# Kernel tuning notes

Measured on AMD Instinct MI355X. Metric: run time of the kernel, lower is better.

## Reference

```python
import math
import jax, jax.numpy as jnp
from jax import lax
import numpy as np

D_MODEL = 1024
BATCH = 32
SEQ = 256
DEPTH = 2
DEC_BATCH = 2
DEC_SEQ = 4096
PAST_LEN = 256

GRID_W = 64
D_A = 512
CONV_K = 31
CONV_PAD = (CONV_K - 1) // 2
H_B = 4
DK_B = 128
DV_B = 128
D_B = H_B * DV_B
CHUNK = 32
H_C = 4
DH_C = 64
D_C = H_C * 2 * DH_C
QBLK = 128
ROPE_BASE = 10000.0
D_FF = ((8 * D_MODEL + 3 * 256 - 1) // (3 * 256)) * 256
SPLIT_SIZES = (2 * D_A, D_B, D_B, D_B, D_B, D_B, D_C, D_C, D_C, 3 * D_MODEL)
IN_COLS = 2 * D_A + 5 * D_B + 3 * D_C + 3 * D_MODEL
N_BRANCH = 3


def rmsnorm(x, g, eps=1e-6):
    xf = x.astype(jnp.float32)
    y = xf * lax.rsqrt(jnp.mean(xf * xf, axis=-1, keepdims=True) + eps)
    return (y * g.astype(jnp.float32)).astype(x.dtype)


def layernorm(x, g, b, eps=1e-5):
    xf = x.astype(jnp.float32)
    mu = jnp.mean(xf, axis=-1, keepdims=True)
    xc = xf - mu
    y = xc * lax.rsqrt(jnp.mean(xc * xc, axis=-1, keepdims=True) + eps)
    return (y * g.astype(jnp.float32) + b.astype(jnp.float32)).astype(x.dtype)


def axial_rope(n):
    rows = n // GRID_W
    row = jnp.broadcast_to(jnp.arange(rows)[:, None], (rows, GRID_W)).reshape(-1).astype(jnp.float32)
    col = jnp.broadcast_to(jnp.arange(GRID_W)[None, :], (rows, GRID_W)).reshape(-1).astype(jnp.float32)
    half = DH_C // 2
    inv = ROPE_BASE ** (-jnp.arange(0, half, 2, dtype=jnp.float32) / half)
    ang = jnp.concatenate([row[:, None] * inv, col[:, None] * inv], axis=-1)
    return jnp.cos(ang), jnp.sin(ang)


def apply_rope(x, cos, sin):
    c = cos[None, :, None, None, :].astype(x.dtype)
    s = sin[None, :, None, None, :].astype(x.dtype)
    x1 = x[..., 0::2]
    x2 = x[..., 1::2]
    return jnp.stack([x1 * c - x2 * s, x1 * s + x2 * c], axis=-1).reshape(x.shape)


def gla_chunk_scan(q, k, v, logf, s0):
    B, N, H, _ = q.shape
    DV = v.shape[-1]
    n = N // CHUNK

    def blocks(t):
        return t.reshape(B, n, CHUNK, H, t.shape[-1]).transpose(1, 0, 3, 2, 4)

    causal = jnp.tril(jnp.ones((CHUNK, CHUNK), dtype=bool))[:, :, None]

    def step(S, inp):
        qc, kc, vc, gc = inp
        b = jnp.cumsum(gc, axis=2)
        o_inter = jnp.einsum('bhtd,bhde->bhte', qc * jnp.exp(b), S)
        diff = b[:, :, :, None, :] - b[:, :, None, :, :]
        decay = jnp.where(causal, jnp.exp(jnp.where(causal, diff, 0.0)), 0.0)
        a = jnp.einsum('bhtsd,bhsd->bhts', qc[:, :, :, None, :] * decay, kc)
        o_intra = jnp.einsum('bhts,bhse->bhte', a, vc)
        b_last = b[:, :, -1:, :]
        S = jnp.exp(b_last[:, :, 0, :])[..., None] * S + jnp.einsum('bhsd,bhse->bhde', kc * jnp.exp(b_last - b), vc)
        return S, o_inter + o_intra

    s_fin, o = lax.scan(step, s0, (blocks(q), blocks(k), blocks(v), blocks(logf)))
    o = o.transpose(1, 0, 3, 2, 4).reshape(B, N, H, DV)
    return o, s_fin


def diff_attention(q, k, v, lam):
    B, N, H, _, DH = q.shape
    nb = N // QBLK
    qb = jnp.moveaxis(q.reshape(B, nb, QBLK, H, 2, DH), 1, 0)
    scale = DH ** -0.5

    def one_block(qblk):
        s = jnp.einsum('bqhcd,bkhcd->bhcqk', qblk, k, preferred_element_type=jnp.float32) * scale
        p = jax.nn.softmax(s, axis=-1)
        w = (p[:, :, 0] - lam * p[:, :, 1]).astype(v.dtype)
        return jnp.einsum('bhqk,bkhe->bqhe', w, v)

    o = lax.map(one_block, qb)
    return jnp.moveaxis(o, 0, 1).reshape(B, N, H, v.shape[-1])


def trunk_layer(x, cvec, l, rope, ctx, params):
    (w_mod, b_mod, norm1, norm2, w_in, conv_w, conv_b, conv_ln_g, conv_ln_b, hgrn_lb, hgrn_norm,
     q_norm, k_norm, lambda_qk, subln, w_branch, w_out, w_ffn_in, w_ffn_out) = params
    B, N, _ = x.shape
    f32 = jnp.float32

    mod = jnp.dot(jax.nn.silu(cvec), w_mod[l]) + b_mod[l]
    sh1, sc1, g1, sh2, sc2, g2 = jnp.split(mod[:, None, :], 6, axis=-1)

    h = rmsnorm(x, norm1[l]) * (1 + sc1) + sh1
    u = h @ w_in[l]
    idx = np.cumsum(SPLIT_SIZES)[:-1].tolist()
    a_glu, hq, hi, hf_f, hf_b, hg, aq, ak, av, gates = jnp.split(u, idx, axis=-1)

    a = a_glu[..., :D_A] * jax.nn.sigmoid(a_glu[..., D_A:])
    a = lax.conv_general_dilated(a, conv_w[l][:, None, :], (1,), [(CONV_PAD, CONV_PAD)],
                                 dimension_numbers=('NWC', 'WIO', 'NWC'), feature_group_count=D_A) + conv_b[l]
    a = jax.nn.silu(layernorm(a, conv_ln_g[l], conv_ln_b[l]))
    y_a = a @ w_branch[l, :D_A]

    sm = jax.nn.softmax(hgrn_lb.astype(f32), axis=0)
    lb = (jnp.cumsum(sm, axis=0)[l] - sm[0]).reshape(2, 1, 1, H_B, DK_B)
    z = jnp.stack([hf_f, hf_b], axis=0).astype(f32).reshape(2, B, N, H_B, DK_B)
    fgate = lb + (1.0 - lb) * jax.nn.sigmoid(z)
    kgate = 1.0 - fgate
    logf = jnp.log(fgate)
    qb_ = jax.nn.silu(hq.astype(f32)).reshape(B, N, H_B, DK_B)
    vb_ = hi.astype(f32).reshape(B, N, H_B, DV_B)
    if ctx is None:
        s0 = jnp.zeros((B, 2, H_B, DK_B, DV_B), f32)
    else:
        s0 = jnp.broadcast_to(ctx[2].astype(f32), (B, 2, H_B, DK_B, DV_B))
    o_f, s_f = gla_chunk_scan(qb_, kgate[0], vb_, logf[0], s0[:, 0])
    fl = lambda t: jnp.flip(t, axis=1)
    o_b, s_b = gla_chunk_scan(fl(qb_), fl(kgate[1]), fl(vb_), fl(logf[1]), s0[:, 1])
    o_hg = rmsnorm(o_f + fl(o_b), hgrn_norm[l]) * jax.nn.silu(hg.astype(f32).reshape(B, N, H_B, DV_B))
    y_b = o_hg.reshape(B, N, D_B).astype(x.dtype) @ w_branch[l, D_A:D_A + D_B]
    new_s = jnp.stack([s_f, s_b], axis=1).astype(x.dtype)

    q = rmsnorm(aq.reshape(B, N, H_C, 2, DH_C), q_norm[l])
    k = rmsnorm(ak.reshape(B, N, H_C, 2, DH_C), k_norm[l])
    v = av.reshape(B, N, H_C, 2 * DH_C)
    if rope is not None:
        q = apply_rope(q, rope[0], rope[1])
        k = apply_rope(k, rope[0], rope[1])
    if ctx is None:
        k_all, v_all = k, v
    else:
        k_all = jnp.concatenate([ctx[0].astype(k.dtype), k], axis=1)
        v_all = jnp.concatenate([ctx[1].astype(v.dtype), v], axis=1)
    lam_init = 0.8 - 0.6 * math.exp(-0.3 * l)
    lq = lambda_qk[l].astype(f32)
    lam = jnp.exp(jnp.sum(lq[0] * lq[1])) - jnp.exp(jnp.sum(lq[2] * lq[3])) + lam_init
    o_c = diff_attention(q, k_all, v_all, lam)
    o_c = rmsnorm(o_c, subln[l]) * (1.0 - lam_init)
    y_c = o_c.reshape(B, N, D_C) @ w_branch[l, D_A + D_B:]

    s = jax.nn.sigmoid(gates.reshape(B, N, N_BRANCH, D_MODEL))
    m = s[:, :, 0] * y_a + s[:, :, 1] * y_b + s[:, :, 2] * y_c
    x = x + g1 * (m @ w_out[l])

    h2 = rmsnorm(x, norm2[l]) * (1 + sc2) + sh2
    gu = h2 @ w_ffn_in[l]
    ff = jax.nn.silu(gu[..., :D_FF]) * gu[..., D_FF:]
    x = x + g2 * (ff @ w_ffn_out[l])
    return x, k, v, new_s


def setup_inputs(seed: int = 0) -> dict:
    key = jax.random.key(seed)
    ks = jax.random.split(key, 32)
    nrm = lambda i, shape, sc: jax.random.normal(ks[i], shape, jnp.float32) * sc
    D = D_MODEL
    return {
        'x_prompt': nrm(0, (BATCH, SEQ, D), 1.0),
        'x_sample': nrm(1, (DEC_BATCH, DEC_SEQ, D), 1.0),
        'cache_k': nrm(2, (DEC_BATCH, DEPTH, PAST_LEN, H_C, 2, DH_C), 1.0),
        'cache_v': nrm(3, (DEC_BATCH, DEPTH, PAST_LEN, H_C, 2 * DH_C), 1.0),
        'state_hgrn': nrm(4, (DEC_BATCH, DEPTH, 2, H_B, DK_B, DV_B), 0.5),
        'c': nrm(5, (DEC_BATCH, D), 1.0),
        'c_ctx': nrm(6, (D,), 1.0),
        'w_mod': nrm(7, (DEPTH, D, 6 * D), 0.5 * D ** -0.5),
        'b_mod': nrm(8, (DEPTH, 6 * D), 0.02),
        'norm1': 1.0 + nrm(9, (DEPTH, D), 0.05),
        'norm2': 1.0 + nrm(10, (DEPTH, D), 0.05),
        'w_in': nrm(11, (DEPTH, D, IN_COLS), D ** -0.5),
        'conv_w': nrm(12, (DEPTH, CONV_K, D_A), CONV_K ** -0.5),
        'conv_b': nrm(13, (DEPTH, D_A), 0.02),
        'conv_ln_g': 1.0 + nrm(14, (DEPTH, D_A), 0.05),
        'conv_ln_b': nrm(15, (DEPTH, D_A), 0.02),
        'hgrn_lb': nrm(16, (DEPTH, 2, D_B), 0.1),
        'hgrn_norm': 1.0 + nrm(17, (DEPTH, DV_B), 0.05),
        'q_norm': 1.0 + nrm(18, (DEPTH, DH_C), 0.05),
        'k_norm': 1.0 + nrm(19, (DEPTH, DH_C), 0.05),
        'lambda_qk': nrm(20, (DEPTH, 4, DH_C), 0.1),
        'subln': 1.0 + nrm(21, (DEPTH, 2 * DH_C), 0.05),
        'w_branch': nrm(22, (DEPTH, D_A + D_B + D_C, D), 512 ** -0.5),
        'w_out': nrm(23, (DEPTH, D, D), D ** -0.5),
        'w_ffn_in': nrm(24, (DEPTH, D, 2 * D_FF), D ** -0.5),
        'w_ffn_out': nrm(25, (DEPTH, D_FF, D), D_FF ** -0.5),
    }


def reference(x_prompt, x_sample, cache_k, cache_v, state_hgrn, c, c_ctx, w_mod, b_mod, norm1, norm2, w_in,
              conv_w, conv_b, conv_ln_g, conv_ln_b, hgrn_lb, hgrn_norm, q_norm, k_norm, lambda_qk, subln,
              w_branch, w_out, w_ffn_in, w_ffn_out):
    params = (w_mod, b_mod, norm1, norm2, w_in, conv_w, conv_b, conv_ln_g, conv_ln_b, hgrn_lb, hgrn_norm,
              q_norm, k_norm, lambda_qk, subln, w_branch, w_out, w_ffn_in, w_ffn_out)

    xp = x_prompt
    cvec_ctx = c_ctx[None, :]
    ks, vs, ss = [], [], []
    for l in range(DEPTH):
        xp, k_l, v_l, s_l = trunk_layer(xp, cvec_ctx, l, None, None, params)
        ks.append(k_l)
        vs.append(v_l)
        ss.append(s_l)
    new_cache_k = jnp.stack(ks, axis=1)
    new_cache_v = jnp.stack(vs, axis=1)
    new_state_hgrn = jnp.stack(ss, axis=1)

    xs = x_sample
    rope = axial_rope(xs.shape[1])
    for l in range(DEPTH):
        ctx = (cache_k[:, l], cache_v[:, l], state_hgrn[:, l])
        xs, _, _, _ = trunk_layer(xs, c, l, rope, ctx, params)

    return (xp, xs, new_cache_k, new_cache_v, new_state_hgrn)
```

## Files before the change

kernel.hip:

```cpp
#include <hip/hip_runtime.h>
#include <hip/hip_cooperative_groups.h>
#include <cstdio>
namespace cg = cooperative_groups;

#ifndef MEGA
#define MEGA 1
#endif

#define DI __device__ __forceinline__
typedef unsigned short bf16_t;
typedef __attribute__((ext_vector_type(8))) short bf16x8;
typedef __attribute__((ext_vector_type(4))) short s16x4;
typedef __attribute__((ext_vector_type(16))) float f32x16;
typedef __attribute__((ext_vector_type(2))) float f32x2;
typedef __attribute__((ext_vector_type(4))) unsigned u32x4;
typedef __attribute__((ext_vector_type(2))) __bf16 bf16x2_t;
#define MFMA(a, b, c) __builtin_amdgcn_mfma_f32_32x32x16_bf16((a), (b), (c), 0, 0, 0)

DI unsigned pk2(float a, float b) { f32x2 v = {a, b}; return __builtin_bit_cast(unsigned, __builtin_convertvector(v, bf16x2_t)); }
DI bf16_t f2bf(float a) { return (bf16_t)(pk2(a, 0.f) & 0xffffu); }
DI float bf2f(bf16_t v) { return __uint_as_float(((unsigned)v) << 16); }
DI float bflo(unsigned u) { return __uint_as_float(u << 16); }
DI float bfhi(unsigned u) { return __uint_as_float(u & 0xffff0000u); }
DI float sigm(float x) { return 1.f / (1.f + __expf(-x)); }
DI float silu(float x) { return x / (1.f + __expf(-x)); }
DI bf16x8 pack8(float a0, float a1, float a2, float a3, float a4, float a5, float a6, float a7) {
  uint4 u; u.x = pk2(a0, a1); u.y = pk2(a2, a3); u.z = pk2(a4, a5); u.w = pk2(a6, a7);
  return __builtin_bit_cast(bf16x8, u);
}
#define PACK_STEP(x, s) pack8(x[8*(s)+0], x[8*(s)+1], x[8*(s)+2], x[8*(s)+3], x[8*(s)+4], x[8*(s)+5], x[8*(s)+6], x[8*(s)+7])
DI bf16x8 ld_perm(const bf16_t* p) {
  s16x4 lo = *(const s16x4*)p; s16x4 hi = *(const s16x4*)(p + 8);
  return __builtin_shufflevector(lo, hi, 0, 1, 2, 3, 4, 5, 6, 7);
}
DI int crow(int i, int hh) { return (i & 3) + 8 * (i >> 2) + 4 * hh; }
DI f32x16 zero16() { f32x16 z; for (int i = 0; i < 16; ++i) z[i] = 0.f; return z; }

constexpr int TOK = 8192;
constexpr int DFF = 2816;
constexpr size_t alignup(size_t x) { return (x + 255) & ~(size_t)255; }
constexpr size_t OFF_WIN  = 0;
constexpr size_t OFF_WBR  = OFF_WIN  + (size_t)8192 * 1024 * 2;
constexpr size_t OFF_WOUT = OFF_WBR  + (size_t)1024 * 1536 * 2;
constexpr size_t OFF_WFI  = OFF_WOUT + (size_t)1024 * 1024 * 2;
constexpr size_t OFF_WFO  = OFF_WFI  + (size_t)5632 * 1024 * 2;
constexpr size_t WSET     = OFF_WFO  + (size_t)1024 * 2816 * 2;
constexpr size_t OFF_MOD  = 2 * WSET;
constexpr size_t OFF_MISC = OFF_MOD  + (size_t)2 * 3 * 6144 * 4;
constexpr size_t OFF_ROPE = OFF_MISC + 4096;
constexpr size_t OFF_H    = OFF_ROPE + (size_t)4096 * 32 * 2 * 4;
constexpr size_t OFF_SEGA = OFF_H    + (size_t)TOK * 1024 * 2;
constexpr size_t OFF_SEGH = OFF_SEGA + (size_t)TOK * 1024 * 2;
constexpr size_t OFF_SEGC = OFF_SEGH + (size_t)TOK * 2560 * 2;
constexpr size_t OFF_SEGG = OFF_SEGC + (size_t)TOK * 1536 * 2;
constexpr size_t OFF_QN   = OFF_SEGG + (size_t)TOK * 3072 * 2;
constexpr size_t OFF_KB   = OFF_QN   + (size_t)TOK * 512 * 2;
constexpr size_t OFF_VT   = OFF_KB   + (size_t)2 * 4 * 2 * 4352 * 64 * 2;
constexpr size_t OFF_ACTA = OFF_VT   + (size_t)2 * 4 * 128 * 4352 * 2;
constexpr size_t OFF_SLOC = OFF_ACTA + (size_t)TOK * 512 * 2;
constexpr size_t OFF_BTOT = OFF_SLOC + (size_t)2 * 4 * 2 * 16 * 16384 * 4;
constexpr size_t OFF_BAR  = OFF_BTOT + (size_t)2 * 4 * 2 * 16 * 128 * 4;
constexpr size_t WS_END   = OFF_BAR + 16384;
constexpr size_t OFF_ACTB = OFF_SEGA;
constexpr size_t OFF_OC   = OFF_SEGC;
constexpr size_t OFF_OSC  = OFF_SEGC + (size_t)TOK * 512 * 2;
constexpr size_t OFF_OSB  = OFF_SEGA + (size_t)TOK * 512 * 2;
constexpr size_t OFF_M    = OFF_H;
constexpr size_t OFF_FF   = OFF_SEGG;

constexpr size_t OUT_CK = (size_t)2 * TOK * 1024;
constexpr size_t OUT_CV = OUT_CK + (size_t)32 * 2 * 256 * 512;
constexpr size_t OUT_ST = OUT_CV + (size_t)32 * 2 * 256 * 512;

constexpr float QSCALE = 0.125f * 1.4426950408889634f;

struct Params { const float* in[26]; float* out; char* ws; };

constexpr int SMEM_BYTES = 73728;

constexpr int GST = 128 * 72;
template <bool DEEP>
DI void gemm_main(f32x16 (&acc)[2][2], const bf16_t* a0, size_t lda32, const bf16_t* b0, const bf16_t* b1, const bf16_t* b2, const bf16_t* b3,
                  int nk, bf16_t* sA, bf16_t* sB, int tid) {
  const int lane = tid & 63, w = tid >> 6, wm = w >> 1, wn = w & 1, r = lane & 31, hh = lane >> 5;
  const int so = (tid >> 3) * 72 + (tid & 7) * 8;
  const bf16_t* a1 = a0 + lda32; const bf16_t* a2 = a1 + lda32; const bf16_t* a3 = a2 + lda32;
  u32x4 pa0, pa1, pa2, pa3, pb0, pb1, pb2, pb3;
  u32x4 qa0, qa1, qa2, qa3, qb0, qb1, qb2, qb3;
#define GLD_P(OFF) { pa0 = *(const u32x4*)(a0 + (OFF)); pa1 = *(const u32x4*)(a1 + (OFF)); pa2 = *(const u32x4*)(a2 + (OFF)); pa3 = *(const u32x4*)(a3 + (OFF)); \
                     pb0 = *(const u32x4*)(b0 + (OFF)); pb1 = *(const u32x4*)(b1 + (OFF)); pb2 = *(const u32x4*)(b2 + (OFF)); pb3 = *(const u32x4*)(b3 + (OFF)); }
#define GLD_Q(OFF) { qa0 = *(const u32x4*)(a0 + (OFF)); qa1 = *(const u32x4*)(a1 + (OFF)); qa2 = *(const u32x4*)(a2 + (OFF)); qa3 = *(const u32x4*)(a3 + (OFF)); \
                     qb0 = *(const u32x4*)(b0 + (OFF)); qb1 = *(const u32x4*)(b1 + (OFF)); qb2 = *(const u32x4*)(b2 + (OFF)); qb3 = *(const u32x4*)(b3 + (OFF)); }
#define LST_P(ST) { bf16_t* nA_ = sA + (ST) * GST + so; bf16_t* nB_ = sB + (ST) * GST + so; \
    *(u32x4*)(nA_) = pa0; *(u32x4*)(nA_ + 32 * 72) = pa1; *(u32x4*)(nA_ + 64 * 72) = pa2; *(u32x4*)(nA_ + 96 * 72) = pa3; \
    *(u32x4*)(nB_) = pb0; *(u32x4*)(nB_ + 32 * 72) = pb1; *(u32x4*)(nB_ + 64 * 72) = pb2; *(u32x4*)(nB_ + 96 * 72) = pb3; }
#define LST_Q(ST) { bf16_t* nA_ = sA + (ST) * GST + so; bf16_t* nB_ = sB + (ST) * GST + so; \
    *(u32x4*)(nA_) = qa0; *(u32x4*)(nA_ + 32 * 72) = qa1; *(u32x4*)(nA_ + 64 * 72) = qa2; *(u32x4*)(nA_ + 96 * 72) = qa3; \
    *(u32x4*)(nB_) = qb0; *(u32x4*)(nB_ + 32 * 72) = qb1; *(u32x4*)(nB_ + 64 * 72) = qb2; *(u32x4*)(nB_ + 96 * 72) = qb3; }
#define GCOMPUTE(ST) { const bf16_t* cA = sA + (ST) * GST + (wm * 64 + r) * 72 + hh * 8; const bf16_t* cB = sB + (ST) * GST + (wn * 64 + r) * 72 + hh * 8; \
  if (DEEP) { \
    bf16x8 fa0[4], fa1[4], fb0[4], fb1[4]; \
    _Pragma("unroll") for (int ks = 0; ks < 4; ++ks) { \
      fa0[ks] = *(const bf16x8*)(cA + ks * 16); fa1[ks] = *(const bf16x8*)(cA + 32 * 72 + ks * 16); \
      fb0[ks] = *(const bf16x8*)(cB + ks * 16); fb1[ks] = *(const bf16x8*)(cB + 32 * 72 + ks * 16); } \
    __builtin_amdgcn_sched_barrier(0); \
    _Pragma("unroll") for (int ks = 0; ks < 4; ++ks) { \
      acc[0][0] = MFMA(fa0[ks], fb0[ks], acc[0][0]); acc[0][1] = MFMA(fa0[ks], fb1[ks], acc[0][1]); \
      acc[1][0] = MFMA(fa1[ks], fb0[ks], acc[1][0]); acc[1][1] = MFMA(fa1[ks], fb1[ks], acc[1][1]); } \
  } else { \
    __builtin_amdgcn_s_setprio(1); \
    _Pragma("unroll") for (int ks = 0; ks < 4; ++ks) { \
      bf16x8 fa0 = *(const bf16x8*)(cA + ks * 16), fa1 = *(const bf16x8*)(cA + 32 * 72 + ks * 16); \
      bf16x8 fb0 = *(const bf16x8*)(cB + ks * 16), fb1 = *(const bf16x8*)(cB + 32 * 72 + ks * 16); \
      acc[0][0] = MFMA(fa0, fb0, acc[0][0]); acc[0][1] = MFMA(fa0, fb1, acc[0][1]); \
      acc[1][0] = MFMA(fa1, fb0, acc[1][0]); acc[1][1] = MFMA(fa1, fb1, acc[1][1]); } \
    __builtin_amdgcn_s_setprio(0); } }
  GLD_P(0);
  __syncthreads();
  LST_P(0);
  if (!DEEP) {
    __syncthreads();
    for (int kt = 0; kt < nk; kt += 2) {
      GLD_P((size_t)(kt + 1) * 64);
      GCOMPUTE(0);
      LST_P(1);
      __syncthreads();
      const bool m2 = kt + 2 < nk;
      if (m2) GLD_P((size_t)(kt + 2) * 64);
      GCOMPUTE(1);
      if (m2) LST_P(0);
      __syncthreads();
    }
    return;
  }
  GLD_P(64);
  __syncthreads();
  for (int kt = 0; kt < nk; kt += 2) {
    const bool m2 = kt + 2 < nk;
    const size_t o2 = (size_t)(kt + 2) * 64;
    if (m2) GLD_Q(o2);
    __builtin_amdgcn_sched_barrier(0);
    GCOMPUTE(0);
    __builtin_amdgcn_sched_barrier(0);
    LST_P(1);
    __syncthreads();
    if (m2) GLD_P(o2 + 64);
    __builtin_amdgcn_sched_barrier(0);
    GCOMPUTE(1);
    __builtin_amdgcn_sched_barrier(0);
    if (m2) LST_Q(0);
    __syncthreads();
  }
#undef GLD_P
#undef GLD_Q
#undef LST_P
#undef LST_Q
#undef GCOMPUTE
}

DI void convert_tile(const Params& p, int layer, int t, char* smem, int tid) {
  const float* src; bf16_t* dst; int K, N;
  char* wb = p.ws + (size_t)layer * WSET;
  if (t < 1024)      { src = p.in[11] + (size_t)layer * 1024 * 8192; dst = (bf16_t*)(wb + OFF_WIN);  K = 1024; N = 8192; }
  else if (t < 1216) { t -= 1024; src = p.in[22] + (size_t)layer * 1536 * 1024; dst = (bf16_t*)(wb + OFF_WBR);  K = 1536; N = 1024; }
  else if (t < 1344) { t -= 1216; src = p.in[23] + (size_t)layer * 1024 * 1024; dst = (bf16_t*)(wb + OFF_WOUT); K = 1024; N = 1024; }
  else if (t < 2048) { t -= 1344; src = p.in[24] + (size_t)layer * 1024 * 5632; dst = (bf16_t*)(wb + OFF_WFI);  K = 1024; N = 5632; }
  else               { t -= 2048; src = p.in[25] + (size_t)layer * 2816 * 1024; dst = (bf16_t*)(wb + OFF_WFO);  K = 2816; N = 1024; }
  const int tn = N >> 8;
  const int n0 = (t % tn) * 256, k0 = (t / tn) * 32;
  float* T = (float*)smem;
  __syncthreads();
  {
    const float* sp = src + (size_t)(k0 + (tid >> 6)) * N + n0 + (tid & 63) * 4;
    float4 v[8];
#pragma unroll
    for (int i = 0; i < 8; ++i) v[i] = *(const float4*)(sp + (size_t)(i * 4) * N);
#pragma unroll
    for (int i = 0; i < 8; ++i) *(float4*)(T + (i * 4 + (tid >> 6)) * 260 + (tid & 63) * 4) = v[i];
  }
  __syncthreads();
  {
    float x[32];
#pragma unroll
    for (int k = 0; k < 32; ++k) x[k] = T[k * 260 + tid];
    bf16_t* dp = dst + (size_t)(n0 + tid) * K + k0;
#pragma unroll
    for (int q = 0; q < 4; ++q)
      *(bf16x8*)(dp + 8 * q) = pack8(x[8 * q], x[8 * q + 1], x[8 * q + 2], x[8 * q + 3], x[8 * q + 4], x[8 * q + 5], x[8 * q + 6], x[8 * q + 7]);
  }
}

DI void mod_item(const Params& p, int it, char* smem, int tid) {
  const int l = it / 96, chunk = it % 96;
  const int lane = tid & 63, w = tid >> 6;
  const int n = chunk * 64 + lane;
  const float* wm = p.in[7] + (size_t)l * 1024 * 6144;
  const float* c0 = p.in[6]; const float* c1 = p.in[5]; const float* c2 = p.in[5] + 1024;
  float a0 = 0.f, a1 = 0.f, a2 = 0.f;
#pragma unroll 32
  for (int k = w * 256; k < w * 256 + 256; ++k) {
    float wv = wm[(size_t)k * 6144 + n];
    a0 += silu(c0[k]) * wv; a1 += silu(c1[k]) * wv; a2 += silu(c2[k]) * wv;
  }
  float* red = (float*)smem;
  __syncthreads();
  red[(w * 3 + 0) * 64 + lane] = a0; red[(w * 3 + 1) * 64 + lane] = a1; red[(w * 3 + 2) * 64 + lane] = a2;
  __syncthreads();
  if (tid < 192) {
    int cv = tid >> 6;
    float s = red[(0 * 3 + cv) * 64 + lane] + red[(1 * 3 + cv) * 64 + lane] + red[(2 * 3 + cv) * 64 + lane] + red[(3 * 3 + cv) * 64 + lane];
    float* mod = (float*)(p.ws + OFF_MOD);
    mod[(size_t)(l * 3 + cv) * 6144 + n] = s + p.in[8][l * 6144 + n];
  }
}
DI void rope_item(const Params& p, int it, int tid) {
  float* rc = (float*)(p.ws + OFF_ROPE);
#pragma unroll
  for (int j = 0; j < 8; ++j) {
    int idx = it * 2048 + tid * 8 + j;
// ... 393 lines not shown
  const int tq = b * ntok + qb * 64 + qsub * 32 + r;
  const bf16_t* QN = (const bf16_t*)(p.ws + OFF_QN);
  const bf16_t* Kg = (const bf16_t*)(p.ws + OFF_KB) + (size_t)bh * 2 * M * 64;
  const bf16_t* Vg = (const bf16_t*)(p.ws + OFF_VT) + (size_t)bh * 128 * M;
  bf16_t* Ks = (bf16_t*)smem;
  bf16x8 bq[4];
#pragma unroll
  for (int ks = 0; ks < 4; ++ks) bq[ks] = *(const bf16x8*)(QN + (size_t)tq * 512 + h * 128 + c * 64 + ks * 16 + hh * 8);
  f32x16 O[4];
  for (int e = 0; e < 4; ++e) O[e] = zero16();
  float mrun = -INFINITY, lrun = 0.f;
  const int nt = M >> 6;
  uint4 rk0, rk1, rk2, rk3, rv0, rv1, rv2, rv3;
  const int ch8 = (tid & 7) * 8;
  const bf16_t* kp0 = Kg + (size_t)((tid >> 3) & 63) * 64 + ch8;
  const bf16_t* kp1 = kp0 + (size_t)M * 64;
  const bf16_t* vp = Vg + (size_t)(tid >> 3) * M + ch8;
#define GLOAD(KT) { \
    rk0 = *(const uint4*)(kp0 + (size_t)(KT) * 4096); rk1 = *(const uint4*)(kp0 + (size_t)(KT) * 4096 + 2048); \
    rk2 = *(const uint4*)(kp1 + (size_t)(KT) * 4096); rk3 = *(const uint4*)(kp1 + (size_t)(KT) * 4096 + 2048); \
    rv0 = *(const uint4*)(vp + (KT) * 64); rv1 = *(const uint4*)(vp + (size_t)32 * M + (KT) * 64); \
    rv2 = *(const uint4*)(vp + (size_t)64 * M + (KT) * 64); rv3 = *(const uint4*)(vp + (size_t)96 * M + (KT) * 64); }
#define VSTORE(E, RV) { uint2 lo_, hi_; lo_.x = RV.x; lo_.y = RV.y; hi_.x = RV.z; hi_.y = RV.w; \
    *(uint2*)(Vs + (E) * 68 + ch8) = lo_; *(uint2*)(Vs + (E) * 68 + ch8 + 4) = hi_; }
  constexpr int AST = 2 * 64 * 72 + 128 * 68;
#define ASTORE(ST) { bf16_t* Kw = Ks + (ST) * AST; bf16_t* Vs = Kw + 2 * 64 * 72; const int key = (tid >> 3) & 63, e = tid >> 3; \
      *(uint4*)(Kw + (key) * 72 + ch8) = rk0; *(uint4*)(Kw + (32 + key) * 72 + ch8) = rk1; \
      *(uint4*)(Kw + (64 + key) * 72 + ch8) = rk2; *(uint4*)(Kw + (96 + key) * 72 + ch8) = rk3; \
      VSTORE(e, rv0); VSTORE(e + 32, rv1); VSTORE(e + 64, rv2); VSTORE(e + 96, rv3); }
  GLOAD(0);
  __syncthreads();
  ASTORE(0);
  if (nt > 1) GLOAD(1);
  __syncthreads();
  for (int kt = 0; kt < nt; ++kt) {
    const bf16_t* Kc = Ks + (kt & 1) * AST;
    const bf16_t* Vc = Kc + 2 * 64 * 72;
    f32x16 S[2];
    const float negm = kt == 0 ? 0.f : -mrun;
    __builtin_amdgcn_s_setprio(1);
#pragma unroll
    for (int kk = 0; kk < 2; ++kk) {
#pragma unroll
      for (int i = 0; i < 16; ++i) S[kk][i] = negm;
#pragma unroll
      for (int ks = 0; ks < 4; ++ks) {
        bf16x8 ka = *(const bf16x8*)(Kc + (c * 64 + kk * 32 + r) * 72 + ks * 16 + hh * 8);
        S[kk] = MFMA(ka, bq[ks], S[kk]);
      }
    }
    __builtin_amdgcn_s_setprio(0);
    float mx = S[0][0];
#pragma unroll
    for (int i = 0; i < 16; ++i) { mx = fmaxf(mx, S[0][i]); mx = fmaxf(mx, S[1][i]); }
    mx = fmaxf(mx, __shfl_xor(mx, 32));
    if (__builtin_amdgcn_ballot_w64(kt == 0 || mx > 8.f) != 0ull) {
      const float dm = fmaxf(mx, 0.f);
      const float mold = kt == 0 ? 0.f : mrun;
      const float mnew = kt == 0 ? mx : mold + dm;
      const float shift = mnew - mold;
      const float alpha = kt == 0 ? 0.f : __builtin_amdgcn_exp2f(-shift);
      mrun = mnew;
      lrun *= alpha;
#pragma unroll
      for (int e = 0; e < 4; ++e)
#pragma unroll
        for (int i = 0; i < 16; ++i) O[e][i] *= alpha;
#pragma unroll
      for (int i = 0; i < 16; ++i) { S[0][i] -= shift; S[1][i] -= shift; }
    }
    f32x2 ps2 = {0.f, 0.f};
#pragma unroll
    for (int i = 0; i < 16; ++i) {
      S[0][i] = __builtin_amdgcn_exp2f(S[0][i]); S[1][i] = __builtin_amdgcn_exp2f(S[1][i]);
      f32x2 t2 = {S[0][i], S[1][i]};
      ps2 += t2;
    }
    lrun += ps2[0] + ps2[1];
    bf16x8 pb[2][2];
    pb[0][0] = PACK_STEP(S[0], 0); pb[0][1] = PACK_STEP(S[0], 1); pb[1][0] = PACK_STEP(S[1], 0); pb[1][1] = PACK_STEP(S[1], 1);
    __builtin_amdgcn_s_setprio(1);
#pragma unroll
    for (int e = 0; e < 4; ++e)
#pragma unroll
      for (int kk = 0; kk < 2; ++kk)
#pragma unroll
        for (int s2 = 0; s2 < 2; ++s2) {
          bf16x8 va = ld_perm(Vc + (e * 32 + r) * 68 + kk * 32 + 16 * s2 + 4 * hh);
          O[e] = MFMA(va, pb[kk][s2], O[e]);
        }
    __builtin_amdgcn_s_setprio(0);
    __builtin_amdgcn_sched_barrier(0);
    if (kt + 1 < nt) {
      ASTORE((kt + 1) & 1);
      if (kt + 2 < nt) GLOAD(kt + 2);
    }
    __syncthreads();
  }
  const float ltot = lrun + __shfl_xor(lrun, 32);
  const float inv = 1.f / ltot;
  float* Xs = (float*)smem;
  __syncthreads();
  if (c == 1) {
#pragma unroll
    for (int e = 0; e < 4; ++e)
#pragma unroll
      for (int i = 0; i < 16; ++i) Xs[(qsub * 64 + e * 16 + i) * 64 + lane] = O[e][i] * inv;
  }
  __syncthreads();
  if (c == 0) {
    const float lam = ((const float*)(p.ws + OFF_MISC))[l];
    float ss = 0.f;
#pragma unroll
    for (int e = 0; e < 4; ++e)
#pragma unroll
      for (int i = 0; i < 16; ++i) {
        float v = O[e][i] * inv - lam * Xs[(qsub * 64 + e * 16 + i) * 64 + lane];
        O[e][i] = v; ss += v * v;
      }
    ss += __shfl_xor(ss, 32);
    const float rn = rsqrtf(ss * (1.f / 128.f) + 1e-6f) * ((const float*)(p.ws + OFF_MISC))[2 + l];
    const float* sl = p.in[21] + l * 128;
    bf16_t* OC = (bf16_t*)(p.ws + OFF_OC) + (size_t)tq * 512 + h * 128;
#pragma unroll
    for (int e = 0; e < 4; ++e)
#pragma unroll
      for (int g4 = 0; g4 < 4; ++g4) {
        const int e0 = e * 32 + 8 * g4 + 4 * hh;
        float4 sw = *(const float4*)(sl + e0);
        uint2 o;
        o.x = pk2(O[e][4 * g4 + 0] * rn * sw.x, O[e][4 * g4 + 1] * rn * sw.y);
        o.y = pk2(O[e][4 * g4 + 2] * rn * sw.z, O[e][4 * g4 + 3] * rn * sw.w);
        *(uint2*)(OC + e0) = o;
      }
  }
}

struct HgrnSmem {
  bf16_t Qs[32 * 136]; bf16_t Ks[32 * 136]; bf16_t KTs[128 * 40]; bf16_t VTs[128 * 40];
  float ebs[128]; float tot[2][128];
  bf16_t raw[3 * 4096];
};
struct HgrnPref { u32x4 z0, z1, q0, q1, v0, v1; };

template <int OUT>
DI void hgrn_prefetch(HgrnPref& pf, const bf16_t* SH, int tk0, int h, int dir, int tid) {
  const bf16_t* g = SH + (size_t)(tk0 + (tid >> 4)) * 2560 + h * 128 + (tid & 15) * 8;
  pf.z0 = *(const u32x4*)(g + 1024 + dir * 512); pf.z1 = *(const u32x4*)(g + 16 * 2560 + 1024 + dir * 512);
  pf.v0 = *(const u32x4*)(g + 512);              pf.v1 = *(const u32x4*)(g + 16 * 2560 + 512);
  if (OUT != 0) { pf.q0 = *(const u32x4*)(g);    pf.q1 = *(const u32x4*)(g + 16 * 2560); }
}

template <int OUT>
DI float hgrn_chunk(const Params& p, HgrnSmem& sm, int l, int tk0, int tkn, int h, int dir, float lbv, f32x16 (&S)[4], HgrnPref& pf, int tid_in) {
  int tid = tid_in;
  asm volatile("" : "+v"(tid));
  int lane = tid & 63, w = tid >> 6, r = lane & 31, hh = lane >> 5;
  int d = tid & 127, half = tid >> 7;
#define REDERIVE { asm volatile("" : "+v"(tid)); lane = tid & 63; w = tid >> 6; r = lane & 31; hh = lane >> 5; d = tid & 127; half = tid >> 7; }
  const bf16_t* SH = (const bf16_t*)(p.ws + OFF_SEGH);
  {
    const int ro = (tid >> 4) * 128 + (tid & 15) * 8;
    *(u32x4*)(sm.raw + ro) = pf.z0; *(u32x4*)(sm.raw + ro + 16 * 128) = pf.z1;
    *(u32x4*)(sm.raw + 8192 + ro) = pf.v0; *(u32x4*)(sm.raw + 8192 + ro + 16 * 128) = pf.v1;
    if (OUT != 0) { *(u32x4*)(sm.raw + 4096 + ro) = pf.q0; *(u32x4*)(sm.raw + 4096 + ro + 16 * 128) = pf.q1; }
  }
  if (tkn >= 0) hgrn_prefetch<OUT>(pf, SH, tkn, h, dir, tid);
  __syncthreads();
  float lf[16], kg[16];
#pragma unroll
  for (int i = 0; i < 16; ++i) {
    const float z = bf2f(sm.raw[(16 * half + i) * 128 + d]);
    const float e = __expf(-z);
    const float sg = 1.f / (1.f + e);
    const float f = lbv + (1.f - lbv) * sg;
    kg[i] = (1.f - lbv) * e * sg;
    lf[i] = __logf(f);
  }
  float run = 0.f;
  if (dir == 0) {
#pragma unroll
    for (int i = 0; i < 16; ++i) { run += lf[i]; lf[i] = run; }
  } else {
#pragma unroll
    for (int i = 15; i >= 0; --i) { run += lf[i]; lf[i] = run; }
  }
  sm.tot[half][d] = run;
  __syncthreads();
  REDERIVE
  const float t0 = sm.tot[0][d], t1 = sm.tot[1][d];
  const float off = dir == 0 ? (half ? t0 : 0.f) : (half ? 0.f : t1);
  if (half == 0) sm.ebs[d] = __expf(t0 + t1);
#pragma unroll
  for (int g8 = 0; g8 < 2; ++g8) {
    float kt[8], vv[8];
#pragma unroll
    for (int i = 0; i < 8; ++i) {
      const int tl = 16 * half + 8 * g8 + i;
      vv[i] = bf2f(sm.raw[8192 + tl * 128 + d]);
      const float bb = lf[8 * g8 + i] + off;
      kt[i] = kg[8 * g8 + i] * __expf(-bb);
      sm.Ks[tl * 136 + d] = f2bf(kt[i]);
      if (OUT != 0) {
        const float qv = bf2f(sm.raw[4096 + tl * 128 + d]);
        sm.Qs[tl * 136 + d] = f2bf(silu(qv) * __expf(bb));
      }
    }
    *(bf16x8*)(sm.KTs + d * 40 + 16 * half + 8 * g8) = pack8(kt[0], kt[1], kt[2], kt[3], kt[4], kt[5], kt[6], kt[7]);
    *(bf16x8*)(sm.VTs + d * 40 + 16 * half + 8 * g8) = pack8(vv[0], vv[1], vv[2], vv[3], vv[4], vv[5], vv[6], vv[7]);
  }
  __syncthreads();
  REDERIVE
  if (OUT != 0) {
    float* OSC = (float*)(p.ws + OFF_OSC);
    __builtin_amdgcn_s_setprio(1);
    f32x16 at = zero16(), at1 = zero16();
#pragma unroll
    for (int ks = 0; ks < 8; ks += 2) {
      bf16x8 ka = *(const bf16x8*)(sm.Ks + r * 136 + ks * 16 + hh * 8);
      bf16x8 qb = *(const bf16x8*)(sm.Qs + r * 136 + ks * 16 + hh * 8);
      at = MFMA(ka, qb, at);
      bf16x8 ka1 = *(const bf16x8*)(sm.Ks + r * 136 + ks * 16 + 16 + hh * 8);
      bf16x8 qb1 = *(const bf16x8*)(sm.Qs + r * 136 + ks * 16 + 16 + hh * 8);
      at1 = MFMA(ka1, qb1, at1);
    }
#pragma unroll
    for (int i = 0; i < 16; ++i) {
      const int srow = crow(i, hh);
      const bool keep = dir == 0 ? (srow <= r) : (srow >= r);
      at[i] = keep ? at[i] + at1[i] : 0.f;
    }
    __builtin_amdgcn_sched_barrier(0);
    f32x16 o = zero16();
#pragma unroll
    for (int s2 = 0; s2 < 2; ++s2) {
      bf16x8 pa = s2 == 0 ? PACK_STEP(at, 0) : PACK_STEP(at, 1);
      bf16x8 vf = ld_perm(sm.VTs + (32 * w + r) * 40 + 16 * s2 + 4 * hh);
      o = MFMA(pa, vf, o);
    }
    __builtin_amdgcn_sched_barrier(0);
    f32x16 o1 = zero16();
#pragma unroll
    for (int dt = 0; dt < 4; ++dt) {
      {
        bf16x8 qa = ld_perm(sm.Qs + r * 136 + 32 * dt + 4 * hh);
        bf16x8 sb = PACK_STEP(S[dt], 0);
        o = MFMA(qa, sb, o);
      }
      {
        bf16x8 qa = ld_perm(sm.Qs + r * 136 + 32 * dt + 16 + 4 * hh);
        bf16x8 sb = PACK_STEP(S[dt], 1);
        o1 = MFMA(qa, sb, o1);
      }
    }
#pragma unroll
    for (int i = 0; i < 16; ++i) o[i] += o1[i];
    __builtin_amdgcn_sched_barrier(0);
    if (OUT == 1) {
#pragma unroll
      for (int i = 0; i < 16; ++i) OSC[(size_t)(tk0 + crow(i, hh)) * 512 + h * 128 + 32 * w + r] = o[i];
    } else {
      bf16_t* OSB = (bf16_t*)(p.ws + OFF_OSB);
#pragma unroll
      for (int i = 0; i < 16; ++i) OSB[(size_t)(tk0 + crow(i, hh)) * 512 + h * 128 + 32 * w + r] = f2bf(o[i]);
    }
  }
  __builtin_amdgcn_sched_barrier(0);
  __builtin_amdgcn_s_setprio(1);
  REDERIVE
#pragma unroll
  for (int dt = 0; dt < 4; ++dt) {
#pragma unroll
    for (int ks = 0; ks < 2; ++ks) {
      bf16x8 ka = *(const bf16x8*)(sm.KTs + (32 * dt + r) * 40 + 16 * ks + 8 * hh);
      bf16x8 vb = *(const bf16x8*)(sm.VTs + (32 * w + r) * 40 + 16 * ks + 8 * hh);
      S[dt] = MFMA(ka, vb, S[dt]);
    }
#pragma unroll
    for (int g4 = 0; g4 < 4; ++g4) {
      float4 e4 = *(const float4*)(sm.ebs + 32 * dt + 8 * g4 + 4 * hh);
      S[dt][4 * g4 + 0] *= e4.x; S[dt][4 * g4 + 1] *= e4.y; S[dt][4 * g4 + 2] *= e4.z; S[dt][4 * g4 + 3] *= e4.w;
    }
  }
  __builtin_amdgcn_s_setprio(0);
  return t0 + t1;
}

DI void state_load(f32x16 (&S)[4], const float* base, int w, int r, int hh) {
  const float* q = base + (4 * hh) * 128 + 32 * w + r;
#pragma unroll
  for (int dt = 0; dt < 4; ++dt)
#pragma unroll
    for (int g4 = 0; g4 < 4; ++g4) {
#pragma unroll
      for (int j = 0; j < 4; ++j) S[dt][4 * g4 + j] = q[j * 128];
      q += 1024;
      asm volatile("" : "+v"(q));
    }
}
DI void state_store(const f32x16 (&S)[4], float* base, int w, int r, int hh) {
  float* q = base + (4 * hh) * 128 + 32 * w + r;
#pragma unroll
  for (int dt = 0; dt < 4; ++dt)
#pragma unroll
    for (int g4 = 0; g4 < 4; ++g4) {
#pragma unroll
      for (int j = 0; j < 4; ++j) q[j * 128] = S[dt][4 * g4 + j];
      q += 1024;
      asm volatile("" : "+v"(q));
    }
}
DI void state_scan(f32x16 (&S)[4], const float* base, const float* ebs, int w, int r, int hh) {
  const float* q = base + (4 * hh) * 128 + 32 * w + r;
#pragma unroll
  for (int dt = 0; dt < 4; ++dt) {
    __builtin_amdgcn_sched_barrier(0);
#pragma unroll
    for (int g4 = 0; g4 < 4; ++g4) {
      float4 e4 = *(const float4*)(ebs + 32 * dt + 8 * g4 + 4 * hh);
      S[dt][4 * g4 + 0] = e4.x * S[dt][4 * g4 + 0] + q[0];
      S[dt][4 * g4 + 1] = e4.y * S[dt][4 * g4 + 1] + q[128];
      S[dt][4 * g4 + 2] = e4.z * S[dt][4 * g4 + 2] + q[256];
      S[dt][4 * g4 + 3] = e4.w * S[dt][4 * g4 + 3] + q[384];
      q += 1024;
      asm volatile("" : "+v"(q));
    }
  }
}

DI float hgrn_lb(const Params& p, int l, int dir, int ch) {
  if (l == 0) return 0.f;
  const float* lb = p.in[16];
  float a = lb[(0 * 2 + dir) * 512 + ch], b = lb[(1 * 2 + dir) * 512 + ch];
  return 1.f / (1.f + __expf(a - b));
}

DI void hgrn_pass1_item(const Params& p, int l, int it, char* smem, int tid) {
  HgrnSmem& sm = *(HgrnSmem*)smem;
  const int j = it & 15, dir = (it >> 4) & 1, h = (it >> 5) & 3, b = it >> 7;
  const int lane = tid & 63, w = tid >> 6, r = lane & 31, hh = lane >> 5;
  const int d = tid & 127;
  const bf16_t* SH = (const bf16_t*)(p.ws + OFF_SEGH);
  const float lbv = hgrn_lb(p, l, dir, h * 128 + d);
  f32x16 S[4];
  for (int i = 0; i < 4; ++i) S[i] = zero16();
  float bt = 0.f;
  const int base = b * 4096 + j * 256;
  HgrnPref pf = {};
  hgrn_prefetch<0>(pf, SH, base + (dir == 0 ? 0 : 7) * 32, h, dir, tid);
  __syncthreads();
#pragma unroll 1
  for (int cc = 0; cc < 8; ++cc) {
    const int c = dir == 0 ? cc : 7 - cc;
    const int cn = dir == 0 ? c + 1 : c - 1;
    bt += hgrn_chunk<0>(p, sm, l, base + c * 32, cc < 7 ? base + cn * 32 : -1, h, dir, lbv, S, pf, tid);
  }
  state_store(S, (float*)(p.ws + OFF_SLOC) + (size_t)it * 16384, w, r, hh);
  if (tid < 128) ((float*)(p.ws + OFF_BTOT))[(size_t)it * 128 + d] = bt;
}

DI void hgrn_pass2_item(const Params& p, int s, int l, int it, char* smem, int tid_in) {
  HgrnSmem& sm = *(HgrnSmem*)smem;
  int tid = tid_in;
  asm volatile("" : "+v"(tid));
  const int nj = s == 0 ? 1 : 16;
  const int ntok = s == 0 ? 256 : 4096;
  const int dir = it & 1, it2 = it >> 1;
  const int j = it2 % nj, bh = it2 / nj, h = bh & 3, b = bh >> 2;
  int lane = tid & 63, w = tid >> 6, r = lane & 31, hh = lane >> 5;
  int d = tid & 127;
#define REDERIVE2 { asm volatile("" : "+v"(tid)); lane = tid & 63; w = tid >> 6; r = lane & 31; hh = lane >> 5; d = tid & 127; }
  const bf16_t* SH = (const bf16_t*)(p.ws + OFF_SEGH);
  const float* SLb = (const float*)(p.ws + OFF_SLOC);
  const float* BTb = (const float*)(p.ws + OFF_BTOT);
  const int base = b * ntok + j * 256;
  const float lbv = hgrn_lb(p, l, dir, h * 128 + d);
  HgrnPref pf = {};
  if (dir == 0) hgrn_prefetch<1>(pf, SH, base, h, 0, tid);
  else          hgrn_prefetch<2>(pf, SH, base + 7 * 32, h, 1, tid);
  f32x16 S[4];
  __syncthreads();
  if (s == 0) { for (int i = 0; i < 4; ++i) S[i] = zero16(); }
  else {
    state_load(S, p.in[4] + (size_t)(((b * 2 + l) * 2 + dir) * 4 + h) * 16384, w, r, hh);
    const int nsteps = dir == 0 ? j : 15 - j;
    float* ebt = (float*)sm.raw;
    for (int q = tid; q < nsteps * 128; q += 256) {
      const int st = q >> 7, dd = q & 127;
      const int jj = dir == 0 ? st : 15 - st;
      ebt[q] = __expf(BTb[(size_t)((bh * 2 + dir) * 16 + jj) * 128 + dd]);
    }
    __syncthreads();
#pragma unroll 1
    for (int st = 0; st < nsteps; ++st) {
      REDERIVE2
      const int jj = dir == 0 ? st : 15 - st;
      state_scan(S, SLb + (size_t)((bh * 2 + dir) * 16 + jj) * 16384, ebt + st * 128, w, r, hh);
    }
    __syncthreads();
  }
  if (dir == 0) {
#pragma unroll 1
    for (int c = 0; c < 8; ++c) hgrn_chunk<1>(p, sm, l, base + c * 32, c < 7 ? base + (c + 1) * 32 : -1, h, 0, lbv, S, pf, tid);
  } else {
#pragma unroll 1
    for (int c = 7; c >= 0; --c) hgrn_chunk<2>(p, sm, l, base + c * 32, c > 0 ? base + (c - 1) * 32 : -1, h, 1, lbv, S, pf, tid);
  }
  if (s == 0) {
    REDERIVE2
    state_store(S, p.out + OUT_ST + (size_t)(((b * 2 + l) * 2 + dir) * 4 + h) * 16384, w, r, hh);
  }
}

DI void hgrn_fin_item(const Params& p, int l, int it, int tid) {
  const int grp = it * 32 + (tid >> 3), sub = tid & 7;
  const int tok = grp >> 2, h = grp & 3;
  const size_t o = (size_t)tok * 512 + h * 128 + 16 * sub;
  const float* of = (const float*)(p.ws + OFF_OSC) + o;
  const bf16_t* ob = (const bf16_t*)(p.ws + OFF_OSB) + o;
  const bf16_t* hgp = (const bf16_t*)(p.ws + OFF_SEGH) + (size_t)tok * 2560 + 2048 + h * 128 + 16 * sub;
  const float* gn = p.in[17] + l * 128 + 16 * sub;
  float x[16];
#pragma unroll
  for (int q = 0; q < 4; ++q) { float4 v = *(const float4*)(of + 4 * q); x[4 * q] = v.x; x[4 * q + 1] = v.y; x[4 * q + 2] = v.z; x[4 * q + 3] = v.w; }
  const u32x4 b0 = *(const u32x4*)ob, b1 = *(const u32x4*)(ob + 8);
  const u32x4 h0 = *(const u32x4*)hgp, h1 = *(const u32x4*)(hgp + 8);
#pragma unroll
  for (int q = 0; q < 4; ++q) { x[2 * q] += bflo(b0[q]); x[2 * q + 1] += bfhi(b0[q]); x[8 + 2 * q] += bflo(b1[q]); x[8 + 2 * q + 1] += bfhi(b1[q]); }
  float ss = 0.f;
#pragma unroll
  for (int j = 0; j < 16; ++j) ss += x[j] * x[j];
  ss += __shfl_xor(ss, 1); ss += __shfl_xor(ss, 2); ss += __shfl_xor(ss, 4);
  const float rn = rsqrtf(ss * (1.f / 128.f) + 1e-6f);
  float y[16];
#pragma unroll
  for (int q = 0; q < 4; ++q) {
    y[2 * q] = x[2 * q] * rn * gn[2 * q] * silu(bflo(h0[q]));             y[2 * q + 1] = x[2 * q + 1] * rn * gn[2 * q + 1] * silu(bfhi(h0[q]));
    y[8 + 2 * q] = x[8 + 2 * q] * rn * gn[8 + 2 * q] * silu(bflo(h1[q])); y[8 + 2 * q + 1] = x[8 + 2 * q + 1] * rn * gn[8 + 2 * q + 1] * silu(bfhi(h1[q]));
  }
  bf16_t* ab = (bf16_t*)(p.ws + OFF_ACTB) + o;
  *(bf16x8*)ab = pack8(y[0], y[1], y[2], y[3], y[4], y[5], y[6], y[7]);
  *(bf16x8*)(ab + 8) = pack8(y[8], y[9], y[10], y[11], y[12], y[13], y[14], y[15]);
}

#define XB_TMO      128
#define XB_XCNT(j)  (256  + 64 * (j))
#define XB_XSUB(j)  (1280 + 64 * (j))
#define XB_XGEN(j)  (2304 + 64 * (j))
#define XB_TOP      3328
#define XB_TOPGEN   3392
#define XCD_BAR_WORDS 3456
#define XB_SPIN_CAP (1u << 22)
#define LAS __attribute__((address_space(3)))
DI unsigned xb_ld(unsigned* p)              { return __hip_atomic_load(p, __ATOMIC_RELAXED, __HIP_MEMORY_SCOPE_AGENT); }
DI unsigned xb_add(unsigned* p, unsigned v) { return __hip_atomic_fetch_add(p, v, __ATOMIC_RELAXED, __HIP_MEMORY_SCOPE_AGENT); }
DI unsigned xb_xcc_id() { return (unsigned)__builtin_amdgcn_s_getreg((3 << 11) | 20) & 0xFu; }
#define XB_SPIN(cond, bar) do { unsigned _sp = 0; while (cond) { __builtin_amdgcn_s_sleep(1); \
    if ((++_sp & 255u) == 0u) { if (xb_ld(&(bar)[XB_TMO])) break; if (_sp > XB_SPIN_CAP) { atomicAdd(&(bar)[XB_TMO], 1u); break; } } } } while (0)
struct XcdBarrier { unsigned* bar; unsigned x; volatile LAS unsigned* st; };
DI XcdBarrier xcd_barrier_post(unsigned* bar, volatile LAS unsigned* st) {
  XcdBarrier b; b.bar = bar; b.x = xb_xcc_id(); b.st = st;
  if (threadIdx.x == 0) (void)xb_add(&bar[XB_XCNT(b.x)], 1u);
  return b;
}
DI void xcd_barrier_complete(unsigned* bar, unsigned x, unsigned& nloc, unsigned& nx) {
  const unsigned G = gridDim.x * gridDim.y * gridDim.z;
  unsigned sum, cnt, mine, sp = 0u;
  for (;;) {
    sum = 0u; cnt = 0u; mine = 0u;
#pragma unroll
    for (unsigned j = 0; j < 16; ++j) { const unsigned c = xb_ld(&bar[XB_XCNT(j)]); sum += c; cnt += (c > 0u) ? 1u : 0u; mine = (j == x) ? c : mine; }
    if (sum == G) break;
    __builtin_amdgcn_s_sleep(1);
    if ((++sp & 255u) == 0u) { if (xb_ld(&bar[XB_TMO])) break; if (sp > XB_SPIN_CAP) { atomicAdd(&bar[XB_TMO], 1u); break; } }
  }
  nloc = mine > 0u ? mine : 1u; nx = cnt > 0u ? cnt : 1u;
}
DI void xcd_barrier(const XcdBarrier& b) {
  asm volatile("s_waitcnt vmcnt(0)" ::: "memory");
  __syncthreads();
  if (threadIdx.x == 0) {
    unsigned* bar = b.bar;
    __builtin_amdgcn_s_waitcnt(0);
    unsigned nloc = b.st[0], nx = b.st[1];
    if (nloc == 0u) { xcd_barrier_complete(bar, b.x, nloc, nx); b.st[0] = nloc; b.st[1] = nx; }
    const unsigned old = xb_add(&bar[XB_XSUB(b.x)], 1u);
    const unsigned gen = old / nloc;
    if (old + 1u == (gen + 1u) * nloc) {
      __builtin_amdgcn_fence(__ATOMIC_RELEASE, "agent");
      asm volatile("s_waitcnt vmcnt(0)" ::: "memory");
      const unsigned og = xb_add(&bar[XB_TOP], 1u);
      const unsigned tg = og / nx;
      if (og + 1u == (tg + 1u) * nx) xb_add(&bar[XB_TOPGEN], 1u);
      else XB_SPIN(xb_ld(&bar[XB_TOPGEN]) == tg, bar);
      __builtin_amdgcn_fence(__ATOMIC_ACQUIRE, "agent");
      xb_add(&bar[XB_XGEN(b.x)], 1u);
      asm volatile("s_waitcnt vmcnt(0)" ::: "memory");
    } else {
      XB_SPIN(xb_ld(&bar[XB_XGEN(b.x)]) == gen, bar);
      __builtin_amdgcn_fence(__ATOMIC_ACQUIRE, "agent");
      asm volatile("s_waitcnt vmcnt(0)" ::: "memory");
    }
  }
  __syncthreads();
}

#define OPQ unsigned zz_ = 0u; asm volatile("" : "+v"(zz_)); int tid = wv64 + (int)__builtin_amdgcn_mbcnt_hi(~0u, __builtin_amdgcn_mbcnt_lo(~0u, zz_)); asm volatile("" : "+v"(tid))

constexpr int NPH = 41;
#ifndef REP
#define REP 0
#endif

__global__ void __launch_bounds__(256, 2) fwd_kernel(Params p, int ph_lo, int ph_hi) {
  __shared__ __attribute__((aligned(16))) char smem[SMEM_BYTES];
  __shared__ uint4 xb_words;
  const int nb = gridDim.x;
  const int wv64 = __builtin_amdgcn_readfirstlane((int)(threadIdx.x & ~63u));
  XcdBarrier xb;
  if (ph_hi - ph_lo > 1) {
    if (threadIdx.x == 0) xb_words = make_uint4(0u, 0u, 0u, 0u);
    __syncthreads();
    xb = xcd_barrier_post((unsigned*)(p.ws + OFF_BAR), (volatile LAS unsigned*)&xb_words);
  }
#if REP
  for (int pp = 2 * ph_lo; pp < 2 * ph_hi; ++pp) {
    const int ph = pp >> 1;
    if ((pp & 1) && (ph == 0 || !((REP >> ((ph - 1) % 10)) & 1))) continue;
#else
  for (int ph = ph_lo; ph < ph_hi; ++ph) {
#endif
    int bid = blockIdx.x;
    asm volatile("" : "+s"(bid));
    if (ph == 0) {
      for (int it = bid; it < 192 + 64 + 1; it += nb) {
        OPQ;
        if (it < 192) mod_item(p, it, smem, tid);
        else if (it < 256) rope_item(p, it - 192, tid);
        else misc_item(p, tid);
      }
    } else {
      const int q = ph - 1;
      const int l = q / 20, s = (q / 10) & 1, k = q % 10;
      if (k == 0 && q != 0) continue;
      switch (k) {
        case 0: {
          for (int it = bid; it < 2048 + 1024; it += nb) {
        OPQ;
            if (it < 2048) norm_item(p, s, l, 0, it, tid);
            else convert_tile(p, 0, it - 2048, smem, tid);
          }
        } break;
        case 1: for (int it = bid; it < 4096; it += nb) { OPQ; gemm1_tile(p, l, it, smem, tid); } break;
        case 2: {
          const int n1 = s == 1 ? 256 : 0;
          const int nq = s == 1 ? 136 : 128;
          const int ncv = (l == 0 && s == 0) ? 1376 : 0;
          for (int it = bid; it < n1 + 512 + nq + ncv; it += nb) {
        OPQ;
            if (it < n1) hgrn_pass1_item(p, l, it, smem, tid);
            else if (it < n1 + 512) conv_item(p, s, l, it - n1, smem, tid);
            else if (it < n1 + 512 + nq) qkprep_item(p, s, l, it - n1 - 512, smem, tid);
            else convert_tile(p, 0, 1024 + it - (n1 + 512 + nq), smem, tid);
          }
        } break;
        case 3:
        {
          const int ncv = (l == 0 && s == 0) ? 2400 : 0;
#if REP
          unsigned* ctr = (unsigned*)(p.ws + OFF_BAR) + 3600 + 4 * q + (pp & 1);
#else
          unsigned* ctr = (unsigned*)(p.ws + OFF_BAR) + 3600 + 4 * q;
#endif
          for (;;) {
            __syncthreads();
            if (threadIdx.x == 0) xb_words.z = atomicAdd(ctr, 1u);
            __syncthreads();
            const int it = (int)xb_words.z;
            if (it >= 256 + 512 + ncv) break;
#if REP
            if ((pp & 1) && (REP & 0x10000) && it < 256) continue;
            if ((pp & 1) && (REP & 0x20000) && it >= 256 && it < 768) continue;
#endif
        OPQ;
            if (it < 256) hgrn_pass2_item(p, s, l, it, smem, tid);
            else if (it < 768) attn_item(p, s, l, it - 256, smem, tid);
            else convert_tile(p, 1, it - 768, smem, tid);
          }
        }
          break;
        case 4: for (int it = bid; it < 1024; it += nb) { OPQ; hgrn_fin_item(p, l, it, tid); } break;
        case 5: for (int it = bid; it < 512; it += nb) { OPQ; branch_tile(p, l, it, smem, tid); } break;
        case 6: for (int it = bid; it < 512; it += nb) { OPQ; resid_tile(p, s, l, 0, it, smem, tid); } break;
        case 7: for (int it = bid; it < 2048; it += nb) { OPQ; norm_item(p, s, l, 1, it, tid); } break;
        case 8: for (int it = bid; it < 64 * 44; it += nb) { OPQ; ffnin_tile(p, l, it, smem, tid); } break;
        case 9: {
          const int nn = (q < 30) ? 2048 : 0;
          const int s2 = s ^ 1, l2 = l + s;
          for (int it = bid; it < 512 + nn; it += nb) {
        OPQ;
            if (it < 512) resid_tile(p, s, l, 1, it, smem, tid);
            else norm_item(p, s2, l2, 0, it - 512, tid);
          }
        } break;
      }
    }
#if REP
    if (pp + 1 < 2 * ph_hi) {
#else
    if (ph + 1 < ph_hi) {
#endif
      if (ph_hi > 100000) cg::this_grid().sync();
      xcd_barrier(xb);
    }
  }
}

extern "C" void kernel_launch(void* const* d_in, const int* in_sizes, int n_in, void* d_out, int out_size, void* d_ws, size_t ws_size,
                              hipStream_t stream) {
  static int grid_blocks = 0;
  if (!grid_blocks) {
    int dev = 0, cus = 0, per_cu = 0;
    hipGetDevice(&dev);
    hipDeviceGetAttribute(&cus, hipDeviceAttributeMultiprocessorCount, dev);
    hipOccupancyMaxActiveBlocksPerMultiprocessor(&per_cu, fwd_kernel, 256, 0);
    if (per_cu < 1) per_cu = 1;
    if (per_cu > 2) per_cu = 2;
    grid_blocks = cus * per_cu;
  }
  if (ws_size < WS_END) { fprintf(stderr, "workspace too small: %zu < %zu\n", ws_size, (size_t)WS_END); return; }
  Params p{};
  for (int i = 0; i < 26; ++i) p.in[i] = (const float*)d_in[i];
  p.out = (float*)d_out;
  p.ws = (char*)d_ws;
#if MEGA
  hipMemsetAsync((char*)d_ws + OFF_BAR, 0, 16384, stream);
  int lo = 0, hi = NPH;
  void* args[] = {&p, &lo, &hi};
  hipError_t e = hipLaunchCooperativeKernel((void*)fwd_kernel, dim3(grid_blocks), dim3(256), args, 0, stream);
  if (e != hipSuccess) fprintf(stderr, "cooperative launch failed: %s (grid %d)\n", hipGetErrorString(e), grid_blocks);
#else
  for (int ph = 0; ph < NPH; ++ph) fwd_kernel<<<grid_blocks, 256, 0, stream>>>(p, ph, ph + 1);
#endif
}
```

Before: 3.340 ms.

## Move prompt-path HGRN pass2 into the conv/qkprep phase with dynamic scheduling

For the context (s==0) path, the HGRN pass-2 items move out of the attention phase and into the earlier phase next to qkprep, conv and convert work. That phase now hands out items through an atomic work counter instead of a static stride. To avoid clobbering buffers still live in that phase, the HGRN outputs are redirected to alternate workspace regions (OFF_H and OFF_SLOC), and the finalize step reads from the matching ones. The aim is to balance load and shorten the attention phase. The risk is aliasing in the reused workspace regions and atomic-counter overhead.

```diff
diff --git a/kernel.hip b/kernel.hip
--- a/kernel.hip
+++ b/kernel.hip
@@ -65,6 +65,8 @@
 constexpr size_t OFF_OC   = OFF_SEGC;
 constexpr size_t OFF_OSC  = OFF_SEGC + (size_t)TOK * 512 * 2;
 constexpr size_t OFF_OSB  = OFF_SEGA + (size_t)TOK * 512 * 2;
+DI size_t osc_off(int s) { return s == 0 ? OFF_H : OFF_OSC; }
+DI size_t osb_off(int s) { return s == 0 ? OFF_SLOC : OFF_OSB; }
 constexpr size_t OFF_M    = OFF_H;
 constexpr size_t OFF_FF   = OFF_SEGG;
 
@@ -764,7 +766,7 @@
 }
 
 template <int OUT>
-DI float hgrn_chunk(const Params& p, HgrnSmem& sm, int l, int tk0, int tkn, int h, int dir, float lbv, f32x16 (&S)[4], HgrnPref& pf, int tid_in) {
+DI float hgrn_chunk(const Params& p, HgrnSmem& sm, int s, int l, int tk0, int tkn, int h, int dir, float lbv, f32x16 (&S)[4], HgrnPref& pf, int tid_in) {
   int tid = tid_in;
   asm volatile("" : "+v"(tid));
   int lane = tid & 63, w = tid >> 6, r = lane & 31, hh = lane >> 5;
@@ -824,7 +826,7 @@
   __syncthreads();
   REDERIVE
   if (OUT != 0) {
-    float* OSC = (float*)(p.ws + OFF_OSC);
+    float* OSC = (float*)(p.ws + osc_off(s));
     __builtin_amdgcn_s_setprio(1);
     f32x16 at = zero16(), at1 = zero16();
 #pragma unroll
@@ -872,7 +874,7 @@
 #pragma unroll
       for (int i = 0; i < 16; ++i) OSC[(size_t)(tk0 + crow(i, hh)) * 512 + h * 128 + 32 * w + r] = o[i];
     } else {
-      bf16_t* OSB = (bf16_t*)(p.ws + OFF_OSB);
+      bf16_t* OSB = (bf16_t*)(p.ws + osb_off(s));
 #pragma unroll
       for (int i = 0; i < 16; ++i) OSB[(size_t)(tk0 + crow(i, hh)) * 512 + h * 128 + 32 * w + r] = f2bf(o[i]);
     }
@@ -965,7 +967,7 @@
   for (int cc = 0; cc < 8; ++cc) {
     const int c = dir == 0 ? cc : 7 - cc;
     const int cn = dir == 0 ? c + 1 : c - 1;
-    bt += hgrn_chunk<0>(p, sm, l, base + c * 32, cc < 7 ? base + cn * 32 : -1, h, dir, lbv, S, pf, tid);
+    bt += hgrn_chunk<0>(p, sm, 1, l, base + c * 32, cc < 7 ? base + cn * 32 : -1, h, dir, lbv, S, pf, tid);
   }
   state_store(S, (float*)(p.ws + OFF_SLOC) + (size_t)it * 16384, w, r, hh);
   if (tid < 128) ((float*)(p.ws + OFF_BTOT))[(size_t)it * 128 + d] = bt;
@@ -1013,10 +1015,10 @@
   }
   if (dir == 0) {
 #pragma unroll 1
-    for (int c = 0; c < 8; ++c) hgrn_chunk<1>(p, sm, l, base + c * 32, c < 7 ? base + (c + 1) * 32 : -1, h, 0, lbv, S, pf, tid);
+    for (int c = 0; c < 8; ++c) hgrn_chunk<1>(p, sm, s, l, base + c * 32, c < 7 ? base + (c + 1) * 32 : -1, h, 0, lbv, S, pf, tid);
   } else {
 #pragma unroll 1
-    for (int c = 7; c >= 0; --c) hgrn_chunk<2>(p, sm, l, base + c * 32, c > 0 ? base + (c - 1) * 32 : -1, h, 1, lbv, S, pf, tid);
+    for (int c = 7; c >= 0; --c) hgrn_chunk<2>(p, sm, s, l, base + c * 32, c > 0 ? base + (c - 1) * 32 : -1, h, 1, lbv, S, pf, tid);
   }
   if (s == 0) {
     REDERIVE2
@@ -1024,12 +1026,12 @@
   }
 }
 
-DI void hgrn_fin_item(const Params& p, int l, int it, int tid) {
+DI void hgrn_fin_item(const Params& p, int s, int l, int it, int tid) {
   const int grp = it * 32 + (tid >> 3), sub = tid & 7;
   const int tok = grp >> 2, h = grp & 3;
   const size_t o = (size_t)tok * 512 + h * 128 + 16 * sub;
-  const float* of = (const float*)(p.ws + OFF_OSC) + o;
-  const bf16_t* ob = (const bf16_t*)(p.ws + OFF_OSB) + o;
+  const float* of = (const float*)(p.ws + osc_off(s)) + o;
+  const bf16_t* ob = (const bf16_t*)(p.ws + osb_off(s)) + o;
   const bf16_t* hgp = (const bf16_t*)(p.ws + OFF_SEGH) + (size_t)tok * 2560 + 2048 + h * 128 + 16 * sub;
   const float* gn = p.in[17] + l * 128 + 16 * sub;
   float x[16];
@@ -1168,6 +1170,22 @@
           const int n1 = s == 1 ? 256 : 0;
           const int nq = s == 1 ? 136 : 128;
           const int ncv = (l == 0 && s == 0) ? 1376 : 0;
+          if (s == 0) {
+            const int ntot = 256 + 512 + nq + ncv;
+            unsigned* ctr = (unsigned*)(p.ws + OFF_BAR) + 3600 + 4 * q + 2;
+            for (;;) {
+              __syncthreads();
+              if (threadIdx.x == 0) xb_words.z = atomicAdd(ctr, 1u);
+              __syncthreads();
+              const int it = (int)xb_words.z;
+              if (it >= ntot) break;
+        OPQ;
+              if (it < 256) hgrn_pass2_item(p, s, l, it, smem, tid);
+              else if (it < 256 + nq) qkprep_item(p, s, l, it - 256, smem, tid);
+              else if (it < 768 + nq) conv_item(p, s, l, it - 256 - nq, smem, tid);
+              else convert_tile(p, 0, 1024 + it - (768 + nq), smem, tid);
+            }
+          } else
           for (int it = bid; it < n1 + 512 + nq + ncv; it += nb) {
         OPQ;
             if (it < n1) hgrn_pass1_item(p, l, it, smem, tid);
@@ -1190,6 +1208,7 @@
             __syncthreads();
             const int it = (int)xb_words.z;
             if (it >= 256 + 512 + ncv) break;
+            if (s == 0 && it < 256) continue;
 #if REP
             if ((pp & 1) && (REP & 0x10000) && it < 256) continue;
             if ((pp & 1) && (REP & 0x20000) && it >= 256 && it < 768) continue;
@@ -1201,7 +1220,7 @@
           }
         }
           break;
-        case 4: for (int it = bid; it < 1024; it += nb) { OPQ; hgrn_fin_item(p, l, it, tid); } break;
+        case 4: for (int it = bid; it < 1024; it += nb) { OPQ; hgrn_fin_item(p, s, l, it, tid); } break;
         case 5: for (int it = bid; it < 512; it += nb) { OPQ; branch_tile(p, l, it, smem, tid); } break;
         case 6: for (int it = bid; it < 512; it += nb) { OPQ; resid_tile(p, s, l, 0, it, smem, tid); } break;
         case 7: for (int it = bid; it < 2048; it += nb) { OPQ; norm_item(p, s, l, 1, it, tid); } break;
```

New measurement: 3.232 ms. 1.03x faster.
